# Performance work log

Hardware: AMD Instinct MI355X
Metric: run time of the kernel (lower is better)

The kernel has to match this reference:

```python
"""Hybrid bidirectional encoder trunk (1 layer) applied to two request groups with shared weights.

Inputs:  x_prompt (BATCH, SEQ, D_MODEL), x_sample (DEC_BATCH, DEC_SEQ, D_MODEL), plus weights.
Outputs: (y_prompt (BATCH, SEQ, D_MODEL), y_sample (DEC_BATCH, DEC_SEQ, D_MODEL)).

Per layer: RMSNorm -> one combined input projection whose columns feed
  branch A: bidirectional S5 diagonal complex state-space layer (associative scan) + GLU to D_MODEL,
  branch B: bidirectional HGRN2 gated linear recurrence with state expansion (chunkwise) + per-head RMSNorm,
            swish output gate, projection to D_MODEL,
  per-channel sigmoid gates (from the same projection) merge the two branches, one output projection,
  residual add; RMSNorm -> PEER product-key single-neuron expert retrieval -> residual add.
Final RMSNorm. 16 learned meta tokens are prepended and dropped from the outputs.
"""
import math
import jax, jax.numpy as jnp
from jax import lax
import numpy as np

D_MODEL = 1024
BATCH = 1
SEQ = 16384
DEPTH = 1
DEC_BATCH = 2
DEC_SEQ = 16384

N_META = 16
EPS = 1e-6
S5_WIDTH = D_MODEL // 2
S5_GROUP = 16
S5_GROUPS = S5_WIDTH // S5_GROUP
S5_STATE = 64
S5_DT_MIN = 0.001
S5_DT_MAX = 0.1
HG_WIDTH = D_MODEL // 2
HG_HEAD_DIM = 128
HG_HEADS = HG_WIDTH // HG_HEAD_DIM
HG_CHUNK = 64
HG_PAD = HG_CHUNK - N_META
PEER_HEADS = 8
PEER_KEYS = 128
PEER_EXPERTS = PEER_KEYS * PEER_KEYS
PEER_QDIM = 256
PEER_HALF = PEER_QDIM // 2
PEER_TOPK = 16
PEER_BLOCK = 256
IN_SIZES = (S5_WIDTH, HG_WIDTH, HG_WIDTH, HG_WIDTH, HG_WIDTH, HG_WIDTH, D_MODEL, D_MODEL)
IN_COLS = S5_WIDTH + 5 * HG_WIDTH + 2 * D_MODEL


def rmsnorm(x, g):
    xf = x.astype(jnp.float32)
    y = xf * lax.rsqrt(jnp.mean(xf * xf, axis=-1, keepdims=True) + EPS) * g.astype(jnp.float32)
    return y.astype(x.dtype)


def _s5_combine(e1, e2):
    a1, b1 = e1
    a2, b2 = e2
    return a1 * a2, a2 * b1 + b2


def s5_mixer(u, lam_re, lam_im, log_step, b_re, b_im, c_re, c_im, d_skip):
    bsz, t, _ = u.shape
    f32 = jnp.float32
    uf = u.astype(f32).reshape(bsz, t, S5_GROUPS, S5_GROUP)
    bu = lax.complex(jnp.einsum('gnc,btgc->btgn', b_re.astype(f32), uf),
                     jnp.einsum('gnc,btgc->btgn', b_im.astype(f32), uf))
    state = None
    for direction in (0, 1):
        lam = lax.complex(lam_re[direction].astype(f32), lam_im[direction].astype(f32))
        step = jnp.exp(log_step[direction].astype(f32))[:, None]
        lam_bar = jnp.exp(lam * step)
        x_in = bu * ((lam_bar - 1.0) / lam)
        a = jnp.broadcast_to(lam_bar, x_in.shape)
        _, xs = lax.associative_scan(_s5_combine, (a, x_in), axis=1, reverse=(direction == 1))
        state = xs if state is None else state + xs
    c_mat = lax.complex(c_re.astype(f32), c_im.astype(f32))
    y = jnp.real(jnp.einsum('gcn,btgn->btgc', c_mat, state)).reshape(bsz, t, S5_WIDTH)
    y = y + d_skip.astype(f32) * u.astype(f32)
    return y.astype(u.dtype)


def hgrn2_chunked(q, log_f, k, v):
    bsz, t, h, dk = q.shape
    dv = v.shape[-1]
    n = t // HG_CHUNK

    def to_chunks(z):
        return z.reshape(bsz, n, HG_CHUNK, h, z.shape[-1]).transpose(1, 0, 3, 2, 4)

    qc, gc, kc, vc = to_chunks(q), to_chunks(log_f), to_chunks(k), to_chunks(v)
    b = jnp.cumsum(gc, axis=3)
    b_last = b[:, :, :, -1:, :]
    q_dec = qc * jnp.exp(b)
    k_inv = kc * jnp.exp(-b)
    k_end = kc * jnp.exp(b_last - b)
    mask = jnp.tril(jnp.ones((HG_CHUNK, HG_CHUNK), dtype=bool))
    scores = jnp.where(mask, jnp.einsum('nbhtd,nbhsd->nbhts', q_dec, k_inv), 0.0)
    o_intra = jnp.einsum('nbhts,nbhsv->nbhtv', scores, vc)
    chunk_kv = jnp.einsum('nbhsd,nbhsv->nbhdv', k_end, vc)
    decay = jnp.exp(b_last[:, :, :, 0, :])

    def step(s_prev, xs):
        q_d, dec, kv = xs
        o = jnp.einsum('bhtd,bhdv->bhtv', q_d, s_prev)
        return dec[..., None] * s_prev + kv, o

    s0 = jnp.zeros((bsz, h, dk, dv), jnp.float32)
    _, o_inter = lax.scan(step, s0, (q_dec, decay, chunk_kv))
    o = o_intra + o_inter
    return o.transpose(1, 0, 3, 2, 4).reshape(bsz, t, h, dv)


def hgrn2_mixer(q_pre, f_fwd, f_bwd, i_in, lb, norm_g):
    bsz, t, _ = q_pre.shape

    def heads(z):
        return z.astype(jnp.float32).reshape(bsz, t, HG_HEADS, HG_HEAD_DIM)

    def pad(z):
        return jnp.pad(z, ((0, 0), (HG_PAD, 0), (0, 0), (0, 0)))

    def flip(z):
        return jnp.flip(z, axis=1)

    q = pad(jax.nn.silu(heads(q_pre)))
    v = pad(heads(i_in))
    lbh = lb.astype(jnp.float32).reshape(HG_HEADS, HG_HEAD_DIM)
    o = None
    for direction, f_pre in enumerate((f_fwd, f_bwd)):
        g = lbh + (1.0 - lbh) * jax.nn.sigmoid(heads(f_pre))
        log_f = pad(jnp.log(g))
        k = pad(1.0 - g)
        if direction == 0:
            od = hgrn2_chunked(q, log_f, k, v)
        else:
            od = flip(hgrn2_chunked(flip(q), flip(log_f), flip(k), flip(v)))
        o = od if o is None else o + od
    o = o[:, HG_PAD:]
    o = o * lax.rsqrt(jnp.mean(o * o, axis=-1, keepdims=True) + EPS)
    return o.reshape(bsz, t, HG_WIDTH) * norm_g.astype(jnp.float32)


def peer(h, w_q, keys, u_tab, v_tab):
    bsz, t, d = h.shape
    flat = h.reshape(-1, d)
    n = flat.shape[0]
    nblk = -(-n // PEER_BLOCK)
    flat = jnp.pad(flat, ((0, nblk * PEER_BLOCK - n), (0, 0))).reshape(nblk, PEER_BLOCK, d)

    def block(hb):
        q = (hb @ w_q).reshape(PEER_BLOCK, PEER_HEADS, 2, PEER_HALF)
        s = jnp.einsum('nhpd,hpkd->nhpk', q, keys).astype(jnp.float32)
        s_top, i_top = lax.top_k(s, PEER_TOPK)
        cand = s_top[:, :, 0, :, None] + s_top[:, :, 1, None, :]
        c_top, c_idx = lax.top_k(cand.reshape(PEER_BLOCK, PEER_HEADS, PEER_TOPK * PEER_TOPK), PEER_TOPK)
        i1 = jnp.take_along_axis(i_top[:, :, 0], c_idx // PEER_TOPK, axis=-1)
        i2 = jnp.take_along_axis(i_top[:, :, 1], c_idx % PEER_TOPK, axis=-1)
        expert = i1 * PEER_KEYS + i2
        gate = jax.nn.softmax(c_top, axis=-1)
        act = jax.nn.gelu(jnp.einsum('nd,nhkd->nhk', hb, u_tab[expert]).astype(jnp.float32), approximate=False)
        return jnp.einsum('nhk,nhkd->nd', (gate * act).astype(hb.dtype), v_tab[expert])

    out = lax.map(block, flat).reshape(-1, d)[:n]
    return out.reshape(bsz, t, d)


def encoder(x, meta, norm1_g, w_in, s5_lam_re, s5_lam_im, s5_log_step, s5_b_re, s5_b_im,
            s5_c_re, s5_c_im, s5_d, w_glu, hg_lb, hg_norm_g, w_hg_out, w_out, norm2_g,
            peer_wq, peer_keys, peer_u, peer_v, final_g):
    bsz = x.shape[0]
    meta_b = jnp.broadcast_to(meta.astype(x.dtype)[None], (bsz, N_META, D_MODEL))
    hs = jnp.concatenate([meta_b, x], axis=1)
    lbs = jnp.cumsum(jax.nn.softmax(hg_lb.astype(jnp.float32), axis=0), axis=0)
    split_at = [int(c) for c in np.cumsum(IN_SIZES)[:-1]]
    for l in range(DEPTH):
        h = rmsnorm(hs, norm1_g[l])
        z = h @ w_in[l]
        u_s5, q_pre, f_fwd, f_bwd, i_in, o_gate, gate_a, gate_b = jnp.split(z, split_at, axis=-1)
        y_s5 = s5_mixer(u_s5, s5_lam_re[l], s5_lam_im[l], s5_log_step[l], s5_b_re[l], s5_b_im[l],
                        s5_c_re[l], s5_c_im[l], s5_d[l])
        ga, gb = jnp.split(jax.nn.gelu(y_s5, approximate=False) @ w_glu[l], 2, axis=-1)
        y_a = ga * jax.nn.sigmoid(gb)
        y_hg = hgrn2_mixer(q_pre, f_fwd, f_bwd, i_in, lbs[l], hg_norm_g[l]) * jax.nn.silu(o_gate.astype(jnp.float32))
        y_b = y_hg.astype(hs.dtype) @ w_hg_out[l]
        mixed = jax.nn.sigmoid(gate_a) * y_a + jax.nn.sigmoid(gate_b) * y_b
        hs = hs + mixed @ w_out[l]
        hs = hs + peer(rmsnorm(hs, norm2_g[l]), peer_wq[l], peer_keys[l], peer_u[l], peer_v[l])
    return rmsnorm(hs, final_g)[:, N_META:]


def setup_inputs(seed: int = 0) -> dict:
    key = jax.random.key(seed)
    ks = jax.random.split(key, 26)
    f32 = jnp.float32

    def nrm(k, shape, s):
        return jax.random.normal(k, shape, f32) * s

    lam_shape = (DEPTH, 2, S5_GROUPS, S5_STATE)
    n_idx = jnp.arange(S5_STATE, dtype=f32)
    log_lo, log_hi = math.log(S5_DT_MIN), math.log(S5_DT_MAX)
    return {
        "x_prompt": nrm(ks[0], (BATCH, SEQ, D_MODEL), 1.0),
        "x_sample": nrm(ks[1], (DEC_BATCH, DEC_SEQ, D_MODEL), 1.0),
        "meta": nrm(ks[2], (N_META, D_MODEL), 1.0),
        "norm1_g": 1.0 + nrm(ks[3], (DEPTH, D_MODEL), 0.01),
        "w_in": nrm(ks[4], (DEPTH, D_MODEL, IN_COLS), D_MODEL ** -0.5),
        "s5_lam_re": -0.5 + nrm(ks[5], lam_shape, 0.01),
        "s5_lam_im": math.pi * n_idx + nrm(ks[6], lam_shape, 0.01),
        "s5_log_step": log_lo + jax.random.uniform(ks[7], (DEPTH, 2, S5_GROUPS), f32) * (log_hi - log_lo),
        "s5_b_re": nrm(ks[8], (DEPTH, S5_GROUPS, S5_STATE, S5_GROUP), (2 * S5_GROUP) ** -0.5),
        "s5_b_im": nrm(ks[9], (DEPTH, S5_GROUPS, S5_STATE, S5_GROUP), (2 * S5_GROUP) ** -0.5),
        "s5_c_re": nrm(ks[10], (DEPTH, S5_GROUPS, S5_GROUP, S5_STATE), S5_STATE ** -0.5),
        "s5_c_im": nrm(ks[11], (DEPTH, S5_GROUPS, S5_GROUP, S5_STATE), S5_STATE ** -0.5),
        "s5_d": nrm(ks[12], (DEPTH, S5_WIDTH), 1.0),
        "w_glu": nrm(ks[13], (DEPTH, S5_WIDTH, 2 * D_MODEL), S5_WIDTH ** -0.5),
        "hg_lb": nrm(ks[14], (DEPTH + 1, HG_WIDTH), 0.1),
        "hg_norm_g": 1.0 + nrm(ks[15], (DEPTH, HG_WIDTH), 0.01),
        "w_hg_out": nrm(ks[16], (DEPTH, HG_WIDTH, D_MODEL), HG_WIDTH ** -0.5),
        "w_out": nrm(ks[17], (DEPTH, D_MODEL, D_MODEL), D_MODEL ** -0.5),
        "norm2_g": 1.0 + nrm(ks[18], (DEPTH, D_MODEL), 0.01),
        "peer_wq": nrm(ks[19], (DEPTH, D_MODEL, PEER_HEADS * PEER_QDIM), D_MODEL ** -0.5),
        "peer_keys": nrm(ks[20], (DEPTH, PEER_HEADS, 2, PEER_KEYS, PEER_HALF), PEER_HALF ** -0.5),
        "peer_u": nrm(ks[21], (DEPTH, PEER_EXPERTS, D_MODEL), D_MODEL ** -0.5),
        "peer_v": nrm(ks[22], (DEPTH, PEER_EXPERTS, D_MODEL), 0.2),
        "final_g": 1.0 + nrm(ks[23], (D_MODEL,), 0.01),
    }


def reference(x_prompt, x_sample, meta, norm1_g, w_in, s5_lam_re, s5_lam_im, s5_log_step, s5_b_re,
              s5_b_im, s5_c_re, s5_c_im, s5_d, w_glu, hg_lb, hg_norm_g, w_hg_out, w_out, norm2_g,
              peer_wq, peer_keys, peer_u, peer_v, final_g):
    y_prompt = encoder(x_prompt, meta, norm1_g, w_in, s5_lam_re, s5_lam_im, s5_log_step, s5_b_re,
                       s5_b_im, s5_c_re, s5_c_im, s5_d, w_glu, hg_lb, hg_norm_g, w_hg_out, w_out,
                       norm2_g, peer_wq, peer_keys, peer_u, peer_v, final_g)
    y_sample = encoder(x_sample, meta, norm1_g, w_in, s5_lam_re, s5_lam_im, s5_log_step, s5_b_re,
                       s5_b_im, s5_c_re, s5_c_im, s5_d, w_glu, hg_lb, hg_norm_g, w_hg_out, w_out,
                       norm2_g, peer_wq, peer_keys, peer_u, peer_v, final_g)
    return (y_prompt, y_sample)
```

## Files before the change

kernel.hip:

```cpp
#include <hip/hip_runtime.h>
#include <hip/hip_cooperative_groups.h>
#include <cstdio>
#include <cstdint>
#include <cmath>
namespace cg = cooperative_groups;

typedef unsigned short u16;
typedef __attribute__((ext_vector_type(8))) short bf16x8;
typedef __attribute__((ext_vector_type(16))) float f32x16;

#define MFMA32(a, b, c) __builtin_amdgcn_mfma_f32_32x32x16_bf16((a), (b), (c), 0, 0, 0)
#define ROWMAP(r, lane) (((r) & 3) + 8 * ((r) >> 2) + 4 * ((lane) >> 5))

constexpr int TP = 16448;
constexpr int NP = 3 * TP;
constexpr int NCH = 257;
constexpr int NCHT = 771;
constexpr int NR = 49152;
constexpr int ZLD = 2560;
constexpr int NTHR = 512;
constexpr int VSM = 64512;
constexpr int SMEM_BYTES = 2 * 256 * 136 * 2;

constexpr size_t OFF_WIN = 0;
// ... 604 lines not shown
    const int hd = tile & 7, h = hd >> 1, dir = hd & 1;
    const int c = (tile >> 3) + dir;
    const size_t row0 = (size_t)seq * TP + c * 64 + hf * 32;
    const u16* kp = ZA + row0 * ZLD + 1024 + dir * 512 + h * 128 + d;
    const u16* vp = ZA + row0 * ZLD + 2048 + h * 128 + d;
    float kv[32], vv[32];
    float t = 0.f;
#pragma unroll
    for (int s = 0; s < 32; s++) { kv[s] = bf2f(kp[(size_t)s * ZLD]); vv[s] = bf2f(vp[(size_t)s * ZLD]); }
#pragma unroll
    for (int s = 0; s < 32; s++) t += __logf(1.f - kv[s]);
    __syncthreads();
    tot[hf * 128 + d] = t;
#pragma unroll
    for (int s8 = 0; s8 < 4; s8++) {
      uint4 o;
      o.x = pack2(vv[s8 * 8 + 0], vv[s8 * 8 + 1]); o.y = pack2(vv[s8 * 8 + 2], vv[s8 * 8 + 3]);
      o.z = pack2(vv[s8 * 8 + 4], vv[s8 * 8 + 5]); o.w = pack2(vv[s8 * 8 + 6], vv[s8 * 8 + 7]);
      *(uint4*)&VT[d * 72 + hf * 32 + s8 * 8] = o;
    }
    __syncthreads();
    const float other = tot[(hf ^ 1) * 128 + d];
    if (dir == 0) {
      float run = (hf == 0) ? other : 0.f;
#pragma unroll
      for (int s = 31; s >= 0; s--) { const float lg = __logf(1.f - kv[s]); kv[s] = kv[s] * __expf(run); run += lg; }
    } else {
      float run = (hf == 1) ? other : 0.f;
#pragma unroll
      for (int s = 0; s < 32; s++) { const float lg = __logf(1.f - kv[s]); kv[s] = kv[s] * __expf(run); run += lg; }
    }
#pragma unroll
    for (int s8 = 0; s8 < 4; s8++) {
      uint4 o;
      o.x = pack2(kv[s8 * 8 + 0], kv[s8 * 8 + 1]); o.y = pack2(kv[s8 * 8 + 2], kv[s8 * 8 + 3]);
      o.z = pack2(kv[s8 * 8 + 4], kv[s8 * 8 + 5]); o.w = pack2(kv[s8 * 8 + 6], kv[s8 * 8 + 7]);
      *(uint4*)&KT[d * 72 + hf * 32 + s8 * 8] = o;
    }
    if (hf == 0) DEC[(hd * NCH + c) * 128 + d] = __expf(t + other);
    __syncthreads();
    f32x16 acc[4];
#pragma unroll
    for (int j = 0; j < 4; j++)
#pragma unroll
      for (int r = 0; r < 16; r++) acc[j][r] = 0.f;
#pragma unroll
    for (int kk = 0; kk < 4; kk++) {
      const int ko = kk * 16 + 8 * (lane >> 5);
      const bf16x8 a = *(const bf16x8*)&VT[(32 * w + (lane & 31)) * 72 + ko];
#pragma unroll
      for (int j = 0; j < 4; j++) {
        const bf16x8 b = *(const bf16x8*)&KT[(32 * j + (lane & 31)) * 72 + ko];
        acc[j] = MFMA32(a, b, acc[j]);
      }
    }
    u16* dst = KV + ((size_t)(hd * NCH + c)) * 16384;
#pragma unroll
    for (int j = 0; j < 4; j++)
#pragma unroll
      for (int r = 0; r < 16; r++) {
        const int v = 32 * w + ROWMAP(r, lane), dd = 32 * j + (lane & 31);
        dst[v * 128 + dd] = f2bf(acc[j][r]);
      }
  }
}

__device__ __forceinline__ void ph_h2(const Params& p) {
  IDX_DECL
  u16* KV = (u16*)(p.ws + OFF_KV);
  const float* DEC = (const float*)(p.ws + OFF_DEC);
  for (int e = bidx_ * NTHR + tidx_; e < 8 * 16384; e += gridDim.x * NTHR) {
    const int hd = e >> 14, vd = e & 16383, d = vd & 127, dir = hd & 1;
    u16* base = KV + (size_t)hd * NCH * 16384 + vd;
    const float* dec = DEC + hd * NCH * 128 + d;
    float S = 0.f;
    for (int c0 = 0; c0 < 256; c0 += 32) {
      float kv[32], dc[32];
#pragma unroll
      for (int j = 0; j < 32; j++) {
        const int c = dir ? 256 - (c0 + j) : c0 + j;
        kv[j] = bf2f(base[(size_t)c * 16384]); dc[j] = dec[c * 128];
      }
#pragma unroll
      for (int j = 0; j < 32; j++) {
        const int c = dir ? 256 - (c0 + j) : c0 + j;
        base[(size_t)c * 16384] = f2bf(S);
        S = dc[j] * S + kv[j];
      }
    }
    const int c = dir ? 0 : 256;
    base[(size_t)c * 16384] = f2bf(S);
  }
}

__device__ __forceinline__ void ph_h3(const Params& p, int seq, char* smem0) {
  IDX_DECL
  char* smem = smem0 + (tidx_ >> 8) * VSM;
  u16* Qt = (u16*)smem;
  u16* Kt = Qt + 64 * 136;
  u16* VT = Kt + 64 * 136;
  u16* At = VT + 128 * 72;
  float* tot = (float*)(At + 64 * 72);
  float* part = tot + 256;
  const u16* ZA = (const u16*)(p.ws + OFF_ZA);
  const u16* KV = (const u16*)(p.ws + OFF_KV);
  u16* YHG = (u16*)(p.ws + OFF_YHG);
  const float* ng = p.in[15];
  const int tid = tidx_ & 255, lane = tid & 63, w = tid >> 6, d = tid & 127, hf = tid >> 7;
  const int wm2 = w >> 1, wn2 = w & 1;
  const int vbid = bidx_ * 2 + (tidx_ >> 8), vgrid = gridDim.x * 2;
  for (int tile0 = 0; tile0 < 256 * 4; tile0 += vgrid) {
    const int tile = min(tile0 + vbid, 256 * 4 - 1);
    const int c = (tile >> 2) + 1, h = tile & 3;
    const size_t row0 = (size_t)seq * TP + c * 64;
    f32x16 o[2];
#pragma unroll
    for (int i = 0; i < 2; i++)
#pragma unroll
      for (int r = 0; r < 16; r++) o[i][r] = 0.f;
    for (int dir = 0; dir < 2; dir++) {
      const int hd = h * 2 + dir;
      const u16* kp = ZA + (row0 + hf * 32) * ZLD + 1024 + dir * 512 + h * 128 + d;
      const u16* qp = ZA + (row0 + hf * 32) * ZLD + 512 + h * 128 + d;
      const u16* vp = ZA + (row0 + hf * 32) * ZLD + 2048 + h * 128 + d;
      float t = 0.f;
#pragma unroll
      for (int s = 0; s < 32; s++) t += __logf(1.f - bf2f(kp[(size_t)s * ZLD]));
      __syncthreads();
      tot[hf * 128 + d] = t;
      if (dir == 0) {
#pragma unroll 2
        for (int s8 = 0; s8 < 4; s8++) {
          float vv[8];
#pragma unroll
          for (int q = 0; q < 8; q++) vv[q] = bf2f(vp[(size_t)(s8 * 8 + q) * ZLD]);
          uint4 o4;
          o4.x = pack2(vv[0], vv[1]); o4.y = pack2(vv[2], vv[3]); o4.z = pack2(vv[4], vv[5]); o4.w = pack2(vv[6], vv[7]);
          *(uint4*)&VT[d * 72 + hf * 32 + s8 * 8] = o4;
        }
      }
      __syncthreads();
      const float other = tot[(hf ^ 1) * 128 + d];
      if (dir == 0) {
        float run = hf ? other : 0.f;
#pragma unroll 1
        for (int sb = 0; sb < 32; sb += 8) {
          float kk_[8], qq_[8];
#pragma unroll
          for (int q = 0; q < 8; q++) { kk_[q] = bf2f(kp[(size_t)(sb + q) * ZLD]); qq_[q] = bf2f(qp[(size_t)(sb + q) * ZLD]); }
#pragma unroll
          for (int q = 0; q < 8; q++) {
            run += __logf(1.f - kk_[q]);
            Qt[(hf * 32 + sb + q) * 136 + d] = f2bf(qq_[q] * __expf(run));
            Kt[(hf * 32 + sb + q) * 136 + d] = f2bf(kk_[q] * __expf(fminf(-run, 80.f)));
          }
        }
      } else {
        float run = hf ? 0.f : other;
#pragma unroll 1
        for (int sb = 24; sb >= 0; sb -= 8) {
          float kk_[8], qq_[8];
#pragma unroll
          for (int q = 0; q < 8; q++) { kk_[q] = bf2f(kp[(size_t)(sb + q) * ZLD]); qq_[q] = bf2f(qp[(size_t)(sb + q) * ZLD]); }
#pragma unroll
          for (int q = 7; q >= 0; q--) {
            run += __logf(1.f - kk_[q]);
            Qt[(hf * 32 + sb + q) * 136 + d] = f2bf(qq_[q] * __expf(run));
            Kt[(hf * 32 + sb + q) * 136 + d] = f2bf(kk_[q] * __expf(fminf(-run, 80.f)));
          }
        }
      }
      __syncthreads();
      f32x16 sc;
#pragma unroll
      for (int r = 0; r < 16; r++) sc[r] = 0.f;
#pragma unroll
      for (int kk = 0; kk < 8; kk++) {
        const int ko = kk * 16 + 8 * (lane >> 5);
        const bf16x8 a = *(const bf16x8*)&Qt[(32 * wm2 + (lane & 31)) * 136 + ko];
        const bf16x8 b = *(const bf16x8*)&Kt[(32 * wn2 + (lane & 31)) * 136 + ko];
        sc = MFMA32(a, b, sc);
      }
#pragma unroll
      for (int r = 0; r < 16; r++) {
        const int tt = 32 * wm2 + ROWMAP(r, lane), ss = 32 * wn2 + (lane & 31);
        const bool keep = dir ? (ss >= tt) : (ss <= tt);
        At[tt * 72 + ss] = f2bf(keep ? sc[r] : 0.f);
      }
      __syncthreads();
#pragma unroll
      for (int kk = 0; kk < 4; kk++) {
        const int ko = kk * 16 + 8 * (lane >> 5);
        const bf16x8 b = *(const bf16x8*)&VT[(32 * w + (lane & 31)) * 72 + ko];
#pragma unroll
        for (int i = 0; i < 2; i++) {
          const bf16x8 a = *(const bf16x8*)&At[(32 * i + (lane & 31)) * 72 + ko];
          o[i] = MFMA32(a, b, o[i]);
        }
      }
      const u16* Sp = KV + ((size_t)(hd * NCH + c)) * 16384 + (32 * w + (lane & 31)) * 128;
#pragma unroll
      for (int kk = 0; kk < 8; kk++) {
        const int ko = kk * 16 + 8 * (lane >> 5);
        const bf16x8 b = *(const bf16x8*)(Sp + ko);
#pragma unroll
        for (int i = 0; i < 2; i++) {
          const bf16x8 a = *(const bf16x8*)&Qt[(32 * i + (lane & 31)) * 136 + ko];
          o[i] = MFMA32(a, b, o[i]);
        }
      }
    }
#pragma unroll
    for (int i = 0; i < 2; i++)
#pragma unroll
      for (int r = 0; r < 16; r++) {
        float s2 = o[i][r] * o[i][r];
        s2 += __shfl_xor(s2, 1); s2 += __shfl_xor(s2, 2); s2 += __shfl_xor(s2, 4);
        s2 += __shfl_xor(s2, 8); s2 += __shfl_xor(s2, 16);
        if ((lane & 31) == 0) part[w * 64 + 32 * i + ROWMAP(r, lane)] = s2;
      }
    __syncthreads();
    const int vcol = h * 128 + 32 * w + (lane & 31);
    const float gn = ng[vcol];
#pragma unroll
    for (int i = 0; i < 2; i++)
#pragma unroll
      for (int r = 0; r < 16; r++) {
        const int tt = 32 * i + ROWMAP(r, lane);
        const float ms = (part[tt] + part[64 + tt] + part[128 + tt] + part[192 + tt]) * (1.f / 128.f);
        YHG[(row0 + tt) * 512 + vcol] = f2bf(o[i][r] * rsqrtf(ms + 1e-6f) * gn);
      }
  }
}

__device__ __forceinline__ void ph_g2(const Params& p, char* smem) {
  IDX_DECL
  const u16* A = (const u16*)((char*)p.out + O2_YS5);
  const u16* W = (const u16*)(p.ws + OFF_WGLU);
  const u16* ZB = (const u16*)(p.ws + OFF_ZA);
  u16* MIX = (u16*)(p.ws + OFF_H);
  const int tid = tidx_;
  u16* Ct = (u16*)smem;
  for (int tile = bidx_; tile < (NR / 256) * 8; tile += gridDim.x) {
    const int mt = tile >> 3, nt = tile & 7;
    const int m0 = prow(mt * 256), n0 = nt * 256;
    f32x4 acc[8][4];
    const u16* Ab = A + (size_t)m0 * 512;
    const u16* Bb = W + (size_t)n0 * 512;
    auto pa = [&](int r, int k) -> const u16* { return Ab + (r * 512 + k); };
    auto pb = [&](int r, int k) -> const u16* { return Bb + (r * 512 + k); };
    gemm512(acc, 512, pa, pb, smem, tid);
    EPI_DECL
    STAGE512(Ct, v_)
    __syncthreads();
    const int cb = n0 >> 1;
#pragma unroll 2
    for (int q = 0; q < 8; q++) {
      const int id = te + 512 * q, row = id >> 4, oc = (id & 15) * 8;
      const size_t gm = (size_t)(m0 + row);
      const u16* cp = &Ct[row * 264 + (oc >> 4) * 32 + (oc & 15)];
      const uint4 ga = *(const uint4*)cp, gb = *(const uint4*)(cp + 16);
      const uint4 sg = *(const uint4*)(ZB + gm * 2048 + cb + oc);
      uint4 o;
      o.x = pack2(lo2f(sg.x) * lo2f(ga.x) * sigm(lo2f(gb.x)), hi2f(sg.x) * hi2f(ga.x) * sigm(hi2f(gb.x)));
      o.y = pack2(lo2f(sg.y) * lo2f(ga.y) * sigm(lo2f(gb.y)), hi2f(sg.y) * hi2f(ga.y) * sigm(hi2f(gb.y)));
      o.z = pack2(lo2f(sg.z) * lo2f(ga.z) * sigm(lo2f(gb.z)), hi2f(sg.z) * hi2f(ga.z) * sigm(hi2f(gb.z)));
      o.w = pack2(lo2f(sg.w) * lo2f(ga.w) * sigm(lo2f(gb.w)), hi2f(sg.w) * hi2f(ga.w) * sigm(hi2f(gb.w)));
      *(uint4*)(MIX + gm * 1024 + cb + oc) = o;
    }
  }
}

__device__ __forceinline__ void ph_g3(const Params& p, char* smem) {
  IDX_DECL
  const u16* A = (const u16*)(p.ws + OFF_YHG);
  const u16* W = (const u16*)(p.ws + OFF_WHG);
  const u16* ZB = (const u16*)(p.ws + OFF_ZA);
  u16* MIX = (u16*)(p.ws + OFF_H);
  const int tid = tidx_;
  u16* Ct = (u16*)smem;
  for (int tile = bidx_; tile < (NR / 256) * 4; tile += gridDim.x) {
    const int mt = tile >> 2, nt = tile & 3;
    const int m0 = prow(mt * 256), n0 = nt * 256;
    f32x4 acc[8][4];
    const u16* Ab = A + (size_t)m0 * 512;
    const u16* Bb = W + (size_t)n0 * 512;
    auto pa = [&](int r, int k) -> const u16* { return Ab + (r * 512 + k); };
    auto pb = [&](int r, int k) -> const u16* { return Bb + (r * 512 + k); };
    gemm512(acc, 512, pa, pb, smem, tid);
    EPI_DECL
    STAGE512(Ct, v_)
    __syncthreads();
#pragma unroll 2
    for (int q = 0; q < 16; q++) {
      const int id = te + 512 * q, row = id >> 5, c8 = (id & 31) * 8;
      const size_t gm = (size_t)(m0 + row);
      const int col = n0 + c8;
      uint4* dst = (uint4*)(MIX + gm * 1024 + col);
      *dst = fma8v(*dst, *(const uint4*)(ZB + gm * 2048 + 1024 + col), *(const uint4*)&Ct[row * 264 + c8]);
    }
  }
}

__device__ __forceinline__ void ph_g4(const Params& p, char* smem) {
  IDX_DECL
  const u16* A = (const u16*)(p.ws + OFF_H);
  const u16* W = (const u16*)(p.ws + OFF_WOUT);
  const int tid = tidx_;
  u16* Ct = (u16*)smem;
  for (int tile = bidx_; tile < (NR / 256) * 4; tile += gridDim.x) {
    const int mt = tile >> 2, nt = tile & 3;
    const int r0 = mt * 256, m0 = prow(r0), n0 = nt * 256;
    f32x4 acc[8][4];
    const u16* Ab = A + (size_t)m0 * 1024;
    const u16* Bb = W + (size_t)n0 * 1024;
    auto pa = [&](int r, int k) -> const u16* { return Ab + (r * 1024 + k); };
    auto pb = [&](int r, int k) -> const u16* { return Bb + (r * 1024 + k); };
    gemm512(acc, 1024, pa, pb, smem, tid);
    EPI_DECL
    STAGE512(Ct, v_)
    __syncthreads();
    const float* xb = xrow(p, r0);
#pragma unroll 4
    for (int q = 0; q < 16; q++) {
      const int id = te + 512 * q, row = id >> 5, c8 = (id & 31) * 8;
      const uint4 c = *(const uint4*)&Ct[row * 264 + c8];
      const float4 xa = *(const float4*)(xb + (size_t)row * 1024 + n0 + c8);
      const float4 xc = *(const float4*)(xb + (size_t)row * 1024 + n0 + c8 + 4);
      float* o = p.out + (size_t)(r0 + row) * 1024 + n0 + c8;
      *(float4*)o = make_float4(xa.x + lo2f(c.x), xa.y + hi2f(c.x), xa.z + lo2f(c.y), xa.w + hi2f(c.y));
      *(float4*)(o + 4) = make_float4(xc.x + lo2f(c.z), xc.y + hi2f(c.z), xc.z + lo2f(c.w), xc.w + hi2f(c.w));
    }
  }
}

__device__ __forceinline__ void ph_norm2(const Params& p) {
  IDX_DECL
  const int lane = tidx_ & 63;
  const int gw = (bidx_ * NTHR + tidx_) >> 6, nw = gridDim.x * (NTHR / 64);
  u16* H2 = (u16*)(p.ws + OFF_ZA);
  const float* g = p.in[18];
  const float4 g0 = ((const float4*)g)[2 * lane], g1 = ((const float4*)g)[2 * lane + 1];
  const float4 g2 = ((const float4*)g)[128 + 2 * lane], g3 = ((const float4*)g)[128 + 2 * lane + 1];
  for (int P = gw; P < NR; P += nw) {
    uint4* dst = (uint4*)(H2 + (size_t)P * 1024);
    const float* src = p.out + (size_t)P * 1024;
    const float4 v0 = ((const float4*)src)[2 * lane], v1 = ((const float4*)src)[2 * lane + 1];
    const float4 v2 = ((const float4*)src)[128 + 2 * lane], v3 = ((const float4*)src)[128 + 2 * lane + 1];
    float ss = v0.x * v0.x + v0.y * v0.y + v0.z * v0.z + v0.w * v0.w + v1.x * v1.x + v1.y * v1.y + v1.z * v1.z + v1.w * v1.w +
               v2.x * v2.x + v2.y * v2.y + v2.z * v2.z + v2.w * v2.w + v3.x * v3.x + v3.y * v3.y + v3.z * v3.z + v3.w * v3.w;
    ss = wsum(ss);
    const float rs = rsqrtf(ss * (1.f / 1024.f) + 1e-6f);
    uint4 o0, o1;
    o0.x = pack2(v0.x * rs * g0.x, v0.y * rs * g0.y); o0.y = pack2(v0.z * rs * g0.z, v0.w * rs * g0.w);
    o0.z = pack2(v1.x * rs * g1.x, v1.y * rs * g1.y); o0.w = pack2(v1.z * rs * g1.z, v1.w * rs * g1.w);
    o1.x = pack2(v2.x * rs * g2.x, v2.y * rs * g2.y); o1.y = pack2(v2.z * rs * g2.z, v2.w * rs * g2.w);
    o1.z = pack2(v3.x * rs * g3.x, v3.y * rs * g3.y); o1.w = pack2(v3.z * rs * g3.z, v3.w * rs * g3.w);
    dst[lane] = o0; dst[64 + lane] = o1;
  }
}

__device__ __forceinline__ void ph_peer_q(const Params& p, char* smem) {
  IDX_DECL
  const u16* H2 = (const u16*)(p.ws + OFF_ZA);
  const u16* W = (const u16*)(p.ws + OFF_WQ);
  const u16* KY = (const u16*)(p.ws + OFF_KEYS);
  float* TK = (float*)(p.ws + OFF_YHG);
  u16* Ct = (u16*)smem;
  float* Sc = (float*)smem;
  const int tid = tidx_;
  for (int tile = bidx_; tile < 192 * 8; tile += gridDim.x) {
    const int ch = tile / (192 * 4), rem = tile - ch * (192 * 4);
    const int mt = rem >> 2, h = ch * 4 + (rem & 3);
    const int m0 = mt * 256, n0 = h * 256;
    f32x4 acc[8][4];
    const u16* Ab = H2 + (size_t)m0 * 1024;
    const u16* Bb = W + (size_t)n0 * 1024;
    auto pa = [&](int r, int k) -> const u16* { return Ab + (r * 1024 + k); };
    auto pb = [&](int r, int k) -> const u16* { return Bb + (r * 1024 + k); };
    gemm512(acc, 1024, pa, pb, smem, tid);
    EPI_DECL
#pragma unroll
    for (int m = 0; m < 8; m++) {
#pragma unroll
      for (int n = 0; n < 4; n++)
#pragma unroll
        for (int j = 0; j < 4; j++)
          Ct[(ewc >> 1) * (256 * 136) + (128 * ewr + 16 * m + 4 * efq + j) * 136 + (ewc & 1) * 64 + 16 * n + efr] = f2bf(acc[m][n][j]);
      __builtin_amdgcn_sched_barrier(0);
    }
    __syncthreads();
    const int row = te >> 1, hf = te & 1;
#pragma unroll 1
    for (int pp = 0; pp < 2; pp++) {
      f32x4 sc[8][2];
#pragma unroll
      for (int m = 0; m < 8; m++)
#pragma unroll
        for (int n = 0; n < 2; n++) { sc[m][n][0] = 0.f; sc[m][n][1] = 0.f; sc[m][n][2] = 0.f; sc[m][n][3] = 0.f; }
      const u16* kb = KY + (size_t)(h * 2 + pp) * 16384;
      const u16* qh = Ct + pp * (256 * 136);
#pragma unroll
      for (int ks = 0; ks < 4; ks++) {
        bf16x8 Bf[2];
#pragma unroll
        for (int n = 0; n < 2; n++) Bf[n] = *(const bf16x8*)(kb + (32 * ewc + 16 * n + efr) * 128 + ks * 32 + efq * 8);
#pragma unroll
        for (int m = 0; m < 8; m++) {
          const bf16x8 At = *(const bf16x8*)&qh[(128 * ewr + 16 * m + efr) * 136 + ks * 32 + efq * 8];
#pragma unroll
          for (int n = 0; n < 2; n++) sc[m][n] = __builtin_amdgcn_mfma_f32_16x16x32_bf16(At, Bf[n], sc[m][n], 0, 0, 0);
        }
      }
      __syncthreads();
      float a[16];
#pragma unroll
      for (int i = 0; i < 16; i++) a[i] = -INFINITY;
#pragma unroll 1
      for (int half = 0; half < 2; half++) {
        if ((ewc >> 1) == half) {
#pragma unroll
          for (int m = 0; m < 8; m++)
#pragma unroll
            for (int n = 0; n < 2; n++)
#pragma unroll
              for (int j = 0; j < 4; j++)
                Sc[(128 * ewr + 16 * m + 4 * efq + j) * 65 + (ewc & 1) * 32 + 16 * n + efr] = sc[m][n][j];
        }
        __syncthreads();
#pragma unroll 4
        for (int kk = 0; kk < 32; kk++) {
          const int key = hf * 32 + kk;
          const float v = Sc[row * 65 + key];
          const unsigned u = (__float_as_uint(v) & ~127u) | (unsigned)(127 - (half * 64 + key));
          ins16(a, __uint_as_float(u));
        }
        __syncthreads();
      }
      float b[16];
#pragma unroll
      for (int i = 0; i < 16; i++) b[i] = __shfl_xor(a[i], 1);
#pragma unroll
      for (int i = 0; i < 16; i++) ins16(a, b[i]);
      float* dst = TK + ((size_t)(m0 + row) * 16 + h * 2 + pp) * 16 + hf * 8;
      float4 o0, o1;
      o0.x = hf ? a[8] : a[0]; o0.y = hf ? a[9] : a[1]; o0.z = hf ? a[10] : a[2]; o0.w = hf ? a[11] : a[3];
      o1.x = hf ? a[12] : a[4]; o1.y = hf ? a[13] : a[5]; o1.z = hf ? a[14] : a[6]; o1.w = hf ? a[15] : a[7];
      ((float4*)dst)[0] = o0; ((float4*)dst)[1] = o1;
    }
  }
}

typedef __attribute__((ext_vector_type(2))) __bf16 bf16x2_t;
__device__ __forceinline__ float dot2bf(unsigned a, unsigned b, float c) {
  return __builtin_amdgcn_fdot2_f32_bf16(__builtin_bit_cast(bf16x2_t, a), __builtin_bit_cast(bf16x2_t, b), c, false);
}
__device__ __forceinline__ float dot8bf(const uint4 a, const uint4 b, float c) {
  c = dot2bf(a.x, b.x, c); c = dot2bf(a.y, b.y, c); c = dot2bf(a.z, b.z, c); c = dot2bf(a.w, b.w, c);
  return c;
}
__device__ __forceinline__ void wave_sync() {
  __builtin_amdgcn_fence(__ATOMIC_RELEASE, "wavefront");
  __builtin_amdgcn_wave_barrier();
  __builtin_amdgcn_fence(__ATOMIC_ACQUIRE, "wavefront");
}
__device__ __forceinline__ void fma8(float (&acc)[16], int o, const uint4 v, float w) {
  acc[o + 0] += w * lo2f(v.x); acc[o + 1] += w * hi2f(v.x); acc[o + 2] += w * lo2f(v.y); acc[o + 3] += w * hi2f(v.y);
  acc[o + 4] += w * lo2f(v.z); acc[o + 5] += w * hi2f(v.z); acc[o + 6] += w * lo2f(v.w); acc[o + 7] += w * hi2f(v.w);
}

__device__ __forceinline__ void ph_peer_final(const Params& p, char* smem) {
  IDX_DECL
  const u16* H2 = (const u16*)(p.ws + OFF_ZA);
  const float* TK = (const float*)(p.ws + OFF_YHG);
  const unsigned char* U8 = (const unsigned char*)(p.ws + OFF_KV);
  const unsigned char* V8 = U8 + (size_t)16384 * 1024;
  const float* SU = (const float*)(V8 + (size_t)16384 * 1024);
  const float* SV = SU + 16384;
  const float* fg = p.in[23];
  const int tid = tidx_, lane = tid & 63, w = tid >> 6;
  int* sel_e = (int*)smem + w * 512;
  float* sel_g = (float*)(smem + 16384) + w * 512;
  const float4 fg0 = ((const float4*)fg)[4 * lane], fg1 = ((const float4*)fg)[4 * lane + 1];
  const float4 fg2 = ((const float4*)fg)[4 * lane + 2], fg3 = ((const float4*)fg)[4 * lane + 3];
  const int b0 = lane & 1, b1 = (lane >> 1) & 1, b2 = (lane >> 2) & 1;
  unsigned* cnt = (unsigned*)(p.ws + OFF_CNT);
  __syncthreads();
  for (;;) {
    unsigned g0 = 0;
    if (lane == 0) g0 = atomicAdd(cnt, 1u);
    const int grp = (int)__builtin_amdgcn_readfirstlane(g0);
    if (grp >= NR / 4) break;
    const int base = grp * 4;
    wave_sync();
    if (lane < 32) {
      const int tk = lane >> 3, hh = lane & 7;
      const int token = base + tk;
      const float* t1 = TK + ((size_t)token * 16 + hh * 2) * 16;
      const float* t2 = t1 + 16;
      float s1[16], s2[16];
#pragma unroll
      for (int q = 0; q < 4; q++) {
        const float4 x = ((const float4*)t1)[q], y = ((const float4*)t2)[q];
        s1[4 * q] = x.x; s1[4 * q + 1] = x.y; s1[4 * q + 2] = x.z; s1[4 * q + 3] = x.w;
        s2[4 * q] = y.x; s2[4 * q + 1] = y.y; s2[4 * q + 2] = y.z; s2[4 * q + 3] = y.w;
      }
      float a[16];
#pragma unroll
      for (int i = 0; i < 16; i++) a[i] = -INFINITY;
#pragma unroll
      for (int i = 0; i < 16; i++)
#pragma unroll
        for (int j = 0; j < 16; j++)
          if ((i + 1) * (j + 1) <= 16) {
            const float sum = s1[i] + s2[j];
            const unsigned u = (__float_as_uint(sum) & ~255u) | (unsigned)(255 - (i * 16 + j));
            ins16(a, __uint_as_float(u));
          }
      float e[16], den = 0.f;
#pragma unroll
      for (int r = 0; r < 16; r++) { e[r] = __expf(a[r] - a[0]); den += e[r]; }
      const float inv = 1.f / den;
#pragma unroll
      for (int r = 0; r < 16; r++) {
        const int code = 255 - (int)(__float_as_uint(a[r]) & 255u);
        const int i1 = 127 - (int)(__float_as_uint(t1[code >> 4]) & 127u);
        const int i2 = 127 - (int)(__float_as_uint(t2[code & 15]) & 127u);
        sel_e[tk * 128 + hh * 16 + r] = i1 * 128 + i2;
        sel_g[tk * 128 + hh * 16 + r] = e[r] * inv;
      }
    }
    wave_sync();
#pragma unroll 1
    for (int tk = 0; tk < 4; tk++) {
      const int token = base + tk;
      const int* se = sel_e + tk * 128;
      const float* sg = sel_g + tk * 128;
      float hr[16];
      {
        const uint4 h0 = ((const uint4*)(H2 + (size_t)token * 1024))[2 * lane];
        const uint4 h1 = ((const uint4*)(H2 + (size_t)token * 1024))[2 * lane + 1];
        hr[0] = lo2f(h0.x); hr[1] = hi2f(h0.x); hr[2] = lo2f(h0.y); hr[3] = hi2f(h0.y);
        hr[4] = lo2f(h0.z); hr[5] = hi2f(h0.z); hr[6] = lo2f(h0.w); hr[7] = hi2f(h0.w);
        hr[8] = lo2f(h1.x); hr[9] = hi2f(h1.x); hr[10] = lo2f(h1.y); hr[11] = hi2f(h1.y);
        hr[12] = lo2f(h1.z); hr[13] = hi2f(h1.z); hr[14] = lo2f(h1.w); hr[15] = hi2f(h1.w);
      }
      float acc[16];
#pragma unroll
      for (int q = 0; q < 16; q++) acc[q] = 0.f;
#pragma unroll 1
      for (int sb = 0; sb < 16; sb++) {
        uint4 ua[8], va[8];
#pragma unroll
        for (int j = 0; j < 8; j++) {
          const int id = se[sb * 8 + j];
          ua[j] = ((const uint4*)(U8 + (size_t)id * 1024))[lane];
        }
#pragma unroll
        for (int j = 0; j < 8; j++) {
          const int id = se[sb * 8 + j];
          va[j] = ((const uint4*)(V8 + (size_t)id * 1024))[lane];
        }
        const int myid = se[sb * 8 + (lane & 7)];
        const float su = SU[myid], sv = SV[myid];
        float pr[8];
#pragma unroll
        for (int j = 0; j < 8; j++) pr[j] = dot16_fp8(ua[j], hr, 0.f);
        float q4[4], r2[2];
#pragma unroll
        for (int i = 0; i < 4; i++) q4[i] = (b0 ? pr[2 * i + 1] : pr[2 * i]) + __shfl_xor(b0 ? pr[2 * i] : pr[2 * i + 1], 1);
#pragma unroll
        for (int i = 0; i < 2; i++) r2[i] = (b1 ? q4[2 * i + 1] : q4[2 * i]) + __shfl_xor(b1 ? q4[2 * i] : q4[2 * i + 1], 2);
        float s = (b2 ? r2[1] : r2[0]) + __shfl_xor(b2 ? r2[0] : r2[1], 4);
        s += __shfl_xor(s, 8); s += __shfl_xor(s, 16); s += __shfl_xor(s, 32);
        const float wgt = sg[sb * 8 + (lane & 7)] * gelu(s * su) * sv;
#pragma unroll
        for (int j = 0; j < 8; j++) {
          const float wj = __uint_as_float(__builtin_amdgcn_readlane(__float_as_uint(wgt), j));
          fma16_fp8(acc, va[j], wj);
        }
      }
      float* orow = p.out + (size_t)token * 1024;
      const float4 x0 = ((const float4*)orow)[4 * lane], x1 = ((const float4*)orow)[4 * lane + 1];
      const float4 x2 = ((const float4*)orow)[4 * lane + 2], x3 = ((const float4*)orow)[4 * lane + 3];
      acc[0] += x0.x; acc[1] += x0.y; acc[2] += x0.z; acc[3] += x0.w;
      acc[4] += x1.x; acc[5] += x1.y; acc[6] += x1.z; acc[7] += x1.w;
      acc[8] += x2.x; acc[9] += x2.y; acc[10] += x2.z; acc[11] += x2.w;
      acc[12] += x3.x; acc[13] += x3.y; acc[14] += x3.z; acc[15] += x3.w;
      float ss = 0.f;
#pragma unroll
      for (int q = 0; q < 16; q++) ss += acc[q] * acc[q];
      ss = wsum(ss);
      const float rs = rsqrtf(ss * (1.f / 1024.f) + 1e-6f);
      ((float4*)orow)[4 * lane] = make_float4(acc[0] * rs * fg0.x, acc[1] * rs * fg0.y, acc[2] * rs * fg0.z, acc[3] * rs * fg0.w);
      ((float4*)orow)[4 * lane + 1] = make_float4(acc[4] * rs * fg1.x, acc[5] * rs * fg1.y, acc[6] * rs * fg1.z, acc[7] * rs * fg1.w);
      ((float4*)orow)[4 * lane + 2] = make_float4(acc[8] * rs * fg2.x, acc[9] * rs * fg2.y, acc[10] * rs * fg2.z, acc[11] * rs * fg2.w);
      ((float4*)orow)[4 * lane + 3] = make_float4(acc[12] * rs * fg3.x, acc[13] * rs * fg3.y, acc[14] * rs * fg3.z, acc[15] * rs * fg3.w);
    }
  }
}


__device__ __forceinline__ void gbar(unsigned* cnt, unsigned target) {
  __syncthreads();
  if (threadIdx.x == 0) {
    __threadfence();
    __hip_atomic_fetch_add(cnt, 1u, __ATOMIC_RELAXED, __HIP_MEMORY_SCOPE_AGENT);
    while (__hip_atomic_load(cnt, __ATOMIC_RELAXED, __HIP_MEMORY_SCOPE_AGENT) < target) __builtin_amdgcn_s_sleep(1);
    __threadfence();
  }
  __syncthreads();
}

__global__ void __launch_bounds__(512, 2) mega(Params p) {
  IDX_DECL
  cg::grid_group grid = cg::this_grid();
  unsigned* gcnt = (unsigned*)(p.ws + OFF_CNT) + 32;
  unsigned gk = 0;
  extern __shared__ __attribute__((aligned(1024))) char smem[];

  if (bidx_ == 0 && tidx_ < 64) ((unsigned*)(p.ws + OFF_CNT))[tidx_] = 0u;
  tconv(p.in[4], (u16*)(p.ws + OFF_WIN), 1024, 5120, false);
  tconv(p.in[13], (u16*)(p.ws + OFF_WGLU), 512, 2048, true);
  tconv(p.in[16], (u16*)(p.ws + OFF_WHG), 512, 1024, false);
  tconv(p.in[17], (u16*)(p.ws + OFF_WOUT), 1024, 1024, false);
  tconv(p.in[19], (u16*)(p.ws + OFF_WQ), 1024, 2048, false);
  pconv(p.in[20], (u16*)(p.ws + OFF_KEYS), 16ull * 128 * 128);
  ph_norm1(p);
  ph_s5_pw(p);
  grid.sync();
  ph_s5_tabs(p);
  ph_g1(p, 0, smem);
  gbar(gcnt, (++gk) * gridDim.x);
  ph_s5_mpart(p);
  ph_s5_egemm(p, smem);
  ph_h1(p, 0, smem);
  gbar(gcnt, (++gk) * gridDim.x);
  ph_s5_carry(p);
  ph_h2(p);
  gbar(gcnt, (++gk) * gridDim.x);
  ph_s5_final(p, smem);
  ph_h3(p, 0, smem);
  gbar(gcnt, (++gk) * gridDim.x);
  for (int seq = 1; seq < 3; seq++) {
    ph_h1(p, seq, smem);
    gbar(gcnt, (++gk) * gridDim.x);
    ph_h2(p);
    gbar(gcnt, (++gk) * gridDim.x);
    ph_h3(p, seq, smem);
    gbar(gcnt, (++gk) * gridDim.x);
  }
  ph_g1(p, 1, smem);
  conv_fp8(p.in[21], (unsigned char*)(p.ws + OFF_KV), (float*)(p.ws + OFF_KV + 2 * 16384ull * 1024));
  conv_fp8(p.in[22], (unsigned char*)(p.ws + OFF_KV) + 16384ull * 1024, (float*)(p.ws + OFF_KV + 2 * 16384ull * 1024) + 16384);
  gbar(gcnt, (++gk) * gridDim.x);
  ph_g2(p, smem);
  gbar(gcnt, (++gk) * gridDim.x);
  ph_g3(p, smem);
  gbar(gcnt, (++gk) * gridDim.x);
  ph_g4(p, smem);
  gbar(gcnt, (++gk) * gridDim.x);
  ph_norm2(p);
  gbar(gcnt, (++gk) * gridDim.x);
  ph_peer_q(p, smem);
  gbar(gcnt, (++gk) * gridDim.x);
  ph_peer_final(p, smem);
}

extern "C" void kernel_launch(void* const* d_in, const int* in_sizes, int n_in,
                              void* d_out, int out_size, void* d_ws, size_t ws_size,
                              hipStream_t stream) {
  static int grid_blocks = 0;
  if (!grid_blocks) {
    int dev = 0, cus = 0, per_cu = 0;
    (void)hipGetDevice(&dev);
    (void)hipDeviceGetAttribute(&cus, hipDeviceAttributeMultiprocessorCount, dev);
    (void)hipFuncSetAttribute((const void*)mega, hipFuncAttributeMaxDynamicSharedMemorySize, SMEM_BYTES);
    (void)hipOccupancyMaxActiveBlocksPerMultiprocessor(&per_cu, mega, NTHR, SMEM_BYTES);
    if (per_cu > 1) per_cu = 1;
    if (per_cu < 1) per_cu = 1;
    grid_blocks = cus * per_cu;
  }
  Params p{};
  for (int i = 0; i < 24; i++) p.in[i] = (const float*)d_in[i];
  p.out = (float*)d_out;
  p.ws = (char*)d_ws;
  void* args[] = {&p};
  hipError_t e = hipLaunchCooperativeKernel((void*)mega, dim3(grid_blocks), dim3(NTHR), args, SMEM_BYTES, stream);
  if (e != hipSuccess) fprintf(stderr, "cooperative launch failed: %s (grid %d)\n", hipGetErrorString(e), grid_blocks);
}
```

Measured before the change: 4.646 ms.

## Fuse GLU and HGRN output GEMM phases; use bitonic sort for PEER top-k

Merges the two separate GEMM phases (S5 GLU projection and HGRN2 output projection with gating) into one tile loop. Each tile now computes the HGRN product, writes it gated into the mix buffer, then runs the GLU GEMM halves and accumulates the gated result in place. This removes one grid-wide barrier and lets a tile reuse its rows while they are still cache-hot. Separately, the PEER top-16 selection replaces serial insertion with a 32-element bitonic sort plus bitonic merges, raising register pressure in exchange for a branch-free selection.

```diff
diff --git a/kernel.hip b/kernel.hip
--- a/kernel.hip
+++ b/kernel.hip
@@ -930,6 +930,72 @@
   }
 }
 
+__device__ __forceinline__ void ph_g23(const Params& p, char* smem) {
+  IDX_DECL
+  const u16* A5 = (const u16*)((char*)p.out + O2_YS5);
+  const u16* AH = (const u16*)(p.ws + OFF_YHG);
+  const u16* WG = (const u16*)(p.ws + OFF_WGLU);
+  const u16* WH = (const u16*)(p.ws + OFF_WHG);
+  const u16* ZB = (const u16*)(p.ws + OFF_ZA);
+  u16* MIX = (u16*)(p.ws + OFF_H);
+  const int tid = tidx_;
+  u16* Ct = (u16*)smem;
+  for (int tile = bidx_; tile < (NR / 256) * 4; tile += gridDim.x) {
+    const int mt = tile >> 2, nt = tile & 3;
+    const int m0 = prow(mt * 256), n0 = nt * 256;
+    f32x4 acc[8][4];
+    {
+      const u16* Ab = AH + (size_t)m0 * 512;
+      const u16* Bb = WH + (size_t)n0 * 512;
+      auto pa = [&](int r, int k) -> const u16* { return Ab + (r * 512 + k); };
+      auto pb = [&](int r, int k) -> const u16* { return Bb + (r * 512 + k); };
+      gemm512(acc, 512, pa, pb, smem, tid);
+    }
+    EPI_DECL
+    STAGE512(Ct, v_)
+    __syncthreads();
+#pragma unroll 1
+    for (int half = 0; half < 2; half++) {
+#pragma unroll 2
+      for (int q = 0; q < 8; q++) {
+        const int id = te + 512 * q, row = id >> 4, oc = (id & 15) * 8;
+        const size_t gm = (size_t)(m0 + row);
+        const int col = n0 + half * 128 + oc;
+        *(uint4*)(MIX + gm * 1024 + col) = mul8(*(const uint4*)(ZB + gm * 2048 + 1024 + col), *(const uint4*)&Ct[row * 264 + half * 128 + oc]);
+      }
+    }
+#pragma unroll 1
+    for (int half = 0; half < 2; half++) {
+      {
+        const u16* Ab = A5 + (size_t)m0 * 512;
+        const u16* Bb = WG + (size_t)(2 * n0 + half * 256) * 512;
+        auto pa = [&](int r, int k) -> const u16* { return Ab + (r * 512 + k); };
+        auto pb = [&](int r, int k) -> const u16* { return Bb + (r * 512 + k); };
+        gemm512(acc, 512, pa, pb, smem, tid);
+      }
+      STAGE512(Ct, v_)
+      __syncthreads();
+#pragma unroll 2
+      for (int q = 0; q < 8; q++) {
+        const int id = te + 512 * q, row = id >> 4, oc = (id & 15) * 8;
+        const size_t gm = (size_t)(m0 + row);
+        const int col = n0 + half * 128 + oc;
+        const u16* cp = &Ct[row * 264 + (oc >> 4) * 32 + (oc & 15)];
+        const uint4 ga = *(const uint4*)cp, gb = *(const uint4*)(cp + 16);
+        const uint4 sg = *(const uint4*)(ZB + gm * 2048 + col);
+        uint4* dst = (uint4*)(MIX + gm * 1024 + col);
+        const uint4 mo = *dst;
+        uint4 o;
+        o.x = pack2(lo2f(mo.x) + lo2f(sg.x) * lo2f(ga.x) * sigm(lo2f(gb.x)), hi2f(mo.x) + hi2f(sg.x) * hi2f(ga.x) * sigm(hi2f(gb.x)));
+        o.y = pack2(lo2f(mo.y) + lo2f(sg.y) * lo2f(ga.y) * sigm(lo2f(gb.y)), hi2f(mo.y) + hi2f(sg.y) * hi2f(ga.y) * sigm(hi2f(gb.y)));
+        o.z = pack2(lo2f(mo.z) + lo2f(sg.z) * lo2f(ga.z) * sigm(lo2f(gb.z)), hi2f(mo.z) + hi2f(sg.z) * hi2f(ga.z) * sigm(hi2f(gb.z)));
+        o.w = pack2(lo2f(mo.w) + lo2f(sg.w) * lo2f(ga.w) * sigm(lo2f(gb.w)), hi2f(mo.w) + hi2f(sg.w) * hi2f(ga.w) * sigm(hi2f(gb.w)));
+        *dst = o;
+      }
+    }
+  }
+}
+
 __device__ __forceinline__ void ph_g4(const Params& p, char* smem) {
   IDX_DECL
   const u16* A = (const u16*)(p.ws + OFF_H);
@@ -988,6 +1054,37 @@
   }
 }
 
+
+__device__ __forceinline__ void sort32_desc(float (&a)[32]) {
+#pragma unroll
+  for (int ks = 1; ks <= 5; ks++) {
+#pragma unroll
+    for (int js = ks - 1; js >= 0; js--) {
+#pragma unroll
+      for (int i = 0; i < 32; i++) {
+        const int k = 1 << ks, j = 1 << js, l = i ^ j;
+        if (l > i) {
+          const bool desc = ((i & k) == 0);
+          const float hi = fmaxf(a[i], a[l]), lo = fminf(a[i], a[l]);
+          a[i] = desc ? hi : lo; a[l] = desc ? lo : hi;
+        }
+      }
+    }
+  }
+}
+__device__ __forceinline__ void merge16_desc(float (&t)[16], const float (&b)[16]) {
+#pragma unroll
+  for (int i = 0; i < 16; i++) t[i] = fmaxf(t[i], b[15 - i]);
+#pragma unroll
+  for (int js = 3; js >= 0; js--) {
+#pragma unroll
+    for (int i = 0; i < 16; i++) {
+      const int j = 1 << js, l = i ^ j;
+      if (l > i) { const float hi = fmaxf(t[i], t[l]), lo = fminf(t[i], t[l]); t[i] = hi; t[l] = lo; }
+    }
+  }
+}
+
 __device__ __forceinline__ void ph_peer_q(const Params& p, char* smem) {
   IDX_DECL
   const u16* H2 = (const u16*)(p.ws + OFF_ZA);
@@ -1042,8 +1139,6 @@
       }
       __syncthreads();
       float a[16];
-#pragma unroll
-      for (int i = 0; i < 16; i++) a[i] = -INFINITY;
 #pragma unroll 1
       for (int half = 0; half < 2; half++) {
         if ((ewc >> 1) == half) {
@@ -1056,20 +1151,29 @@
                 Sc[(128 * ewr + 16 * m + 4 * efq + j) * 65 + (ewc & 1) * 32 + 16 * n + efr] = sc[m][n][j];
         }
         __syncthreads();
-#pragma unroll 4
+        float v[32];
+#pragma unroll
         for (int kk = 0; kk < 32; kk++) {
           const int key = hf * 32 + kk;
-          const float v = Sc[row * 65 + key];
-          const unsigned u = (__float_as_uint(v) & ~127u) | (unsigned)(127 - (half * 64 + key));
-          ins16(a, __uint_as_float(u));
+          const float x = Sc[row * 65 + key];
+          v[kk] = __uint_as_float((__float_as_uint(x) & ~127u) | (unsigned)(127 - (half * 64 + key)));
+        }
+        sort32_desc(v);
+        if (half == 0) {
+#pragma unroll
+          for (int i = 0; i < 16; i++) a[i] = v[i];
+        } else {
+          float b2[16];
+#pragma unroll
+          for (int i = 0; i < 16; i++) b2[i] = v[i];
+          merge16_desc(a, b2);
         }
         __syncthreads();
       }
       float b[16];
 #pragma unroll
       for (int i = 0; i < 16; i++) b[i] = __shfl_xor(a[i], 1);
-#pragma unroll
-      for (int i = 0; i < 16; i++) ins16(a, b[i]);
+      merge16_desc(a, b);
       float* dst = TK + ((size_t)(m0 + row) * 16 + h * 2 + pp) * 16 + hf * 8;
       float4 o0, o1;
       o0.x = hf ? a[8] : a[0]; o0.y = hf ? a[9] : a[1]; o0.z = hf ? a[10] : a[2]; o0.w = hf ? a[11] : a[3];
@@ -1282,9 +1386,7 @@
   conv_fp8(p.in[21], (unsigned char*)(p.ws + OFF_KV), (float*)(p.ws + OFF_KV + 2 * 16384ull * 1024));
   conv_fp8(p.in[22], (unsigned char*)(p.ws + OFF_KV) + 16384ull * 1024, (float*)(p.ws + OFF_KV + 2 * 16384ull * 1024) + 16384);
   gbar(gcnt, (++gk) * gridDim.x);
-  ph_g2(p, smem);
-  gbar(gcnt, (++gk) * gridDim.x);
-  ph_g3(p, smem);
+  ph_g23(p, smem);
   gbar(gcnt, (++gk) * gridDim.x);
   ph_g4(p, smem);
   gbar(gcnt, (++gk) * gridDim.x);
```

Measured after the change: 4.572 ms. No clear change (-1.6%).
